# Kernel optimization log

Hardware: AMD Instinct MI355X
Metric: run time of the kernel (lower is better)

The kernel has to match this reference:

```python
import math
import jax
import jax.numpy as jnp
from jax import lax

D_MODEL = 1024
BATCH = 32
SEQ = 256
DEPTH = 2
DEC_BATCH = 8
DEC_SEQ = 2048
PAST_LEN = 256

GRID_W = 64
EPS = 1e-6
N_EVEN = (DEPTH + 1) // 2
N_ODD = DEPTH // 2

SSD_HEADS = 8
SSD_HEAD_DIM = 64
SSD_WIDTH = SSD_HEADS * SSD_HEAD_DIM
SSD_GROUPS = 2
SSD_HPG = SSD_HEADS // SSD_GROUPS
SSD_STATE = 64
SSD_GN = SSD_GROUPS * SSD_STATE
SSD_XBC = SSD_WIDTH + 2 * SSD_GN
SSD_CHUNK = 128
CONV_W = 5

NA_HEADS = 8
NA_HEAD_DIM = 64
NA_WIDTH = NA_HEADS * NA_HEAD_DIM
NA_ROWS = 8
NA_COLS = 16
NA_SCALE = NA_HEAD_DIM ** -0.5
CTX_BLOCK = 128

O_XBC = SSD_WIDTH
O_DT = O_XBC + SSD_XBC
O_Q = O_DT + SSD_HEADS
O_K = O_Q + NA_WIDTH
O_V = O_K + NA_WIDTH
EVEN_IN = O_V + NA_WIDTH
EVEN_MIX = SSD_WIDTH + NA_WIDTH

S5_GROUP_CH = 16
S5_GROUPS = 32
S5_WIDTH = S5_GROUPS * S5_GROUP_CH
S5_STATE = 64

FNET_GROUP_CH = 64
FNET_GROUPS = 8
FNET_WIDTH = FNET_GROUPS * FNET_GROUP_CH
ODD_IN = S5_WIDTH + FNET_WIDTH

FFN_HIDDEN = -(-8 * D_MODEL // (3 * 256)) * 256


def rmsnorm(x, g):
    xf = x.astype(jnp.float32)
    y = xf * lax.rsqrt(jnp.mean(xf * xf, axis=-1, keepdims=True) + EPS)
    return (y * g.astype(jnp.float32)).astype(x.dtype)


def adaln(cond, w, b):
    m = jax.nn.silu(cond) @ w + b
    return jnp.split(m, 6, axis=-1)


def modulate(h, shift, scale):
    return h * (1 + scale[:, None]) + shift[:, None]


def swiglu(h, w1, w3, w2):
    return (jax.nn.silu(h @ w1) * (h @ w3)) @ w2


def dwconv(x, w, bias):
    ch = x.shape[-1]
    y = lax.conv_general_dilated(
        x, w[:, None, :].astype(x.dtype), window_strides=(1,),
        padding=[(CONV_W // 2, CONV_W // 2)],
        dimension_numbers=('NWC', 'WIO', 'NWC'), feature_group_count=ch)
    return y + bias.astype(x.dtype)


def ssd_scan(x, dt, a, bmat, cmat, s0):
    f32 = jnp.float32
    b, L, H, P = x.shape
    N = bmat.shape[-1]
    Q = SSD_CHUNK
    nc = L // Q
    xdt = (x.astype(f32) * dt[..., None]).reshape(b, nc, Q, H, P)
    bc = bmat.astype(f32).reshape(b, nc, Q, H, N)
    cc = cmat.astype(f32).reshape(b, nc, Q, H, N)
    cum = jnp.cumsum((dt * a).reshape(b, nc, Q, H), axis=2)
    causal = jnp.tril(jnp.ones((Q, Q), dtype=bool))[None, None, :, :, None]
    seg = cum[:, :, :, None, :] - cum[:, :, None, :, :]
    decay = jnp.exp(jnp.where(causal, seg, -jnp.inf))
    cb = jnp.einsum('bcihn,bcjhn->bcijh', cc, bc)
    y_diag = jnp.einsum('bcijh,bcjhp->bcihp', cb * decay, xdt)
    to_end = jnp.exp(cum[:, :, -1:, :] - cum)
    chunk_states = jnp.einsum('bcjhn,bcjh,bcjhp->bchpn', bc, to_end, xdt)
    chunk_decay = jnp.exp(cum[:, :, -1, :])

    def step(s, inp):
        cs, cd = inp
        return s * cd[:, :, None, None] + cs, s

    s_final, s_in = lax.scan(
        step, s0.astype(f32),
        (jnp.moveaxis(chunk_states, 1, 0), jnp.moveaxis(chunk_decay, 1, 0)))
    s_in = jnp.moveaxis(s_in, 0, 1)
    y_off = jnp.einsum('bcihn,bchpn,bcih->bcihp', cc, s_in, jnp.exp(cum))
    return (y_diag + y_off).reshape(b, L, H, P), s_final


def ssd_mixer(z, xbc, dt_raw, conv_w, conv_b, a_log, dt_bias, d_skip, norm_g, s0):
    f32 = jnp.float32
    b, L, _ = z.shape
    xbc = jax.nn.silu(dwconv(xbc, conv_w, conv_b))
    xs = xbc[..., :SSD_WIDTH].reshape(b, L, SSD_HEADS, SSD_HEAD_DIM)
    bm = jnp.repeat(
        xbc[..., SSD_WIDTH:SSD_WIDTH + SSD_GN].reshape(b, L, SSD_GROUPS, SSD_STATE),
        SSD_HPG, axis=2)
    cm = jnp.repeat(
        xbc[..., SSD_WIDTH + SSD_GN:].reshape(b, L, SSD_GROUPS, SSD_STATE),
        SSD_HPG, axis=2)
    y = d_skip.astype(f32)[:, None] * xs.astype(f32)
    finals = []
    for d in range(2):
        dt = jax.nn.softplus(dt_raw.astype(f32) + dt_bias[d].astype(f32))
        a = -jnp.exp(a_log[d].astype(f32))
        if d == 0:
            yd, sf = ssd_scan(xs, dt, a, bm, cm, s0[:, 0])
        else:
            yd, sf = ssd_scan(
                jnp.flip(xs, 1), jnp.flip(dt, 1), a,
                jnp.flip(bm, 1), jnp.flip(cm, 1), s0[:, 1])
            yd = jnp.flip(yd, 1)
        y = y + yd
        finals.append(sf)
    y = y.reshape(b, L, SSD_WIDTH) * jax.nn.silu(z.astype(f32))
    y = rmsnorm(y, norm_g)
    return y.astype(z.dtype), jnp.stack(finals, axis=1)


def ctx_attention(q, k, v):
    b, Lc, H, Dh = q.shape
    nb = Lc // CTX_BLOCK
    qb = jnp.moveaxis(q.reshape(b, nb, CTX_BLOCK, H, Dh), 1, 0)

    def blk(qi):
        s = jnp.einsum('bqhd,bkhd->bhqk', qi, k).astype(jnp.float32) * NA_SCALE
        p = jax.nn.softmax(s, axis=-1).astype(v.dtype)
        return jnp.einsum('bhqk,bkhd->bqhd', p, v)

    o = lax.map(blk, qb)
    return jnp.moveaxis(o, 0, 1).reshape(b, Lc, H * Dh)


def latent_na(q, k, v, k_ctx, v_ctx, rpb):
    b, L, H, Dh = q.shape
    rows = L // GRID_W
    kr = min(NA_ROWS, rows)
    qg = q.reshape(b, rows, GRID_W, H, Dh)
    kg = k.reshape(b, rows, GRID_W, H, Dh)
    vg = v.reshape(b, rows, GRID_W, H, Dh)
    col = jnp.arange(GRID_W)
    cs = jnp.clip(col - NA_COLS // 2, 0, GRID_W - NA_COLS)
    col_ok = (col[None, :] >= cs[:, None]) & (col[None, :] < cs[:, None] + NA_COLS)
    dc_idx = jnp.clip(col[None, :] - col[:, None] + NA_COLS - 1, 0, 2 * NA_COLS - 2)
    rpb32 = rpb.astype(jnp.float32)

    def row_block(r):
        rs = jnp.clip(r - kr // 2, 0, rows - kr)
        qr = lax.dynamic_index_in_dim(qg, r, axis=1, keepdims=False)
        kb = lax.dynamic_slice_in_dim(kg, rs, kr, axis=1)
        vb = lax.dynamic_slice_in_dim(vg, rs, kr, axis=1)
        dr_idx = rs + jnp.arange(kr) - r + NA_ROWS - 1
        bias = rpb32[:, dr_idx][:, :, dc_idx]
        s_loc = (jnp.einsum('bqhd,bikhd->bhqik', qr, kb).astype(jnp.float32) * NA_SCALE
                 + jnp.transpose(bias, (0, 2, 1, 3))[None])
        s_loc = jnp.where(col_ok[None, None, :, None, :], s_loc, -jnp.inf)
        s_loc = s_loc.reshape(b, H, GRID_W, kr * GRID_W)
        s_ctx = jnp.einsum('bqhd,bkhd->bhqk', qr, k_ctx).astype(jnp.float32) * NA_SCALE
        p = jax.nn.softmax(jnp.concatenate([s_loc, s_ctx], axis=-1), axis=-1).astype(v.dtype)
        p_loc = p[..., :kr * GRID_W].reshape(b, H, GRID_W, kr, GRID_W)
        return (jnp.einsum('bhqik,bikhd->bqhd', p_loc, vb)
                + jnp.einsum('bhqk,bkhd->bqhd', p[..., kr * GRID_W:], v_ctx))

    o = lax.map(row_block, jnp.arange(rows))
    return jnp.moveaxis(o, 0, 1).reshape(b, L, H * Dh)


def even_project(h, w_in):
    b, L, _ = h.shape
    p = h @ w_in
    heads = lambda t: t.reshape(b, L, NA_HEADS, NA_HEAD_DIM)
    return (p[..., :O_XBC], p[..., O_XBC:O_DT], p[..., O_DT:O_Q],
            heads(p[..., O_Q:O_K]), heads(p[..., O_K:O_V]), heads(p[..., O_V:]))


def even_context(h, w_in, conv_w, conv_b, a_log, dt_bias, d_skip, ssd_g, w_out):
    z, xbc, dt_raw, q, k, v = even_project(h, w_in)
    s0 = jnp.zeros((h.shape[0], 2, SSD_HEADS, SSD_HEAD_DIM, SSD_STATE), jnp.float32)
    y_ssd, st = ssd_mixer(z, xbc, dt_raw, conv_w, conv_b, a_log, dt_bias, d_skip, ssd_g, s0)
    o_na = ctx_attention(q, k, v)
    return jnp.concatenate([y_ssd, o_na.astype(y_ssd.dtype)], axis=-1) @ w_out, k, v, st


def even_latent(h, w_in, conv_w, conv_b, a_log, dt_bias, d_skip, ssd_g, rpb, w_out,
                k_ctx, v_ctx, s0):
    z, xbc, dt_raw, q, k, v = even_project(h, w_in)
    y_ssd, _ = ssd_mixer(z, xbc, dt_raw, conv_w, conv_b, a_log, dt_bias, d_skip, ssd_g, s0)
    o_na = latent_na(q, k, v, k_ctx.astype(k.dtype), v_ctx.astype(v.dtype), rpb)
    return jnp.concatenate([y_ssd, o_na.astype(y_ssd.dtype)], axis=-1) @ w_out


def s5_discretize(lam_re, lam_im, log_step):
    step = jnp.exp(log_step)[:, None]
    mag = jnp.exp(lam_re * step)
    a_re = mag * jnp.cos(lam_im * step)
    a_im = mag * jnp.sin(lam_im * step)
    den = lam_re * lam_re + lam_im * lam_im
    k_re = ((a_re - 1) * lam_re + a_im * lam_im) / den
    k_im = (a_im * lam_re - (a_re - 1) * lam_im) / den
    return a_re, a_im, k_re, k_im


def s5_scan(a_re, a_im, bu_re, bu_im, s0_re, s0_im):
    bu_re = bu_re.at[:, 0].add(a_re * s0_re - a_im * s0_im)
    bu_im = bu_im.at[:, 0].add(a_re * s0_im + a_im * s0_re)
    ar = jnp.broadcast_to(a_re, bu_re.shape)
    ai = jnp.broadcast_to(a_im, bu_im.shape)

    def combine(e1, e2):
        a1r, a1i, b1r, b1i = e1
        a2r, a2i, b2r, b2i = e2
        return (a1r * a2r - a1i * a2i, a1r * a2i + a1i * a2r,
                a2r * b1r - a2i * b1i + b2r, a2r * b1i + a2i * b1r + b2i)

    _, _, xr, xi = lax.associative_scan(combine, (ar, ai, bu_re, bu_im), axis=1)
    return xr, xi


def s5_mixer(u, lam_re, lam_im, log_step, b_re, b_im, c_re, c_im, d_skip, glu_w, glu_b, s0):
    f32 = jnp.float32
    b, L, _ = u.shape
    uf = u.astype(f32)
    ug = uf.reshape(b, L, S5_GROUPS, S5_GROUP_CH)
    br, bi, cr, ci = (t.astype(f32) for t in (b_re, b_im, c_re, c_im))
    s0 = s0.astype(f32)
    y = uf * d_skip.astype(f32)
    finals = []
    for d in range(2):
        a_re, a_im, k_re, k_im = s5_discretize(
            lam_re[d].astype(f32), lam_im[d].astype(f32), log_step[d].astype(f32))
        bb_re = k_re[..., None] * br - k_im[..., None] * bi
        bb_im = k_re[..., None] * bi + k_im[..., None] * br
        ud = ug if d == 0 else jnp.flip(ug, axis=1)
        bu_re = jnp.einsum('blgc,gpc->blgp', ud, bb_re)
        bu_im = jnp.einsum('blgc,gpc->blgp', ud, bb_im)
# ... rest of the reference not shown
```

## Files before the change

### kernel.hip

```cpp
#include <hip/hip_runtime.h>
#include <hip/hip_cooperative_groups.h>
#include <cstdio>
#include <cstdint>
namespace cg = cooperative_groups;

#ifndef MK_MODE
#define MK_MODE 0
#endif

#define LAS __attribute__((address_space(3)))
typedef unsigned short bf16;
typedef short bf16x8 __attribute__((ext_vector_type(8)));
typedef float f32x4 __attribute__((ext_vector_type(4)));
typedef unsigned u32x4 __attribute__((ext_vector_type(4)));
typedef unsigned u32x2 __attribute__((ext_vector_type(2)));

constexpr int D = 1024, TC = 8192, TL = 16384, T = 24576, FF = 2816;
constexpr int PLD = 2816;
constexpr int PZ = 0, PQ = 512, PX = 1024, PK = 1792, PV = 2304;
constexpr int NPH = 20;
constexpr int LDS_BYTES = 147456;
constexpr int SLOT_OFF = LDS_BYTES - 64;
constexpr size_t MiB = 1u << 20;
constexpr size_t WS_CTL = 0, CTL_BYTES = 1048576, WS_BAR = 4096;
constexpr size_t WS_MODV = 64 * 1024;
constexpr size_t WS_RSS = 512 * 1024;
constexpr size_t WS_SW = 249 * MiB;
constexpr size_t WS_DT = 1 * MiB;
constexpr size_t WS_WEVIN = 2 * MiB;
constexpr size_t WS_WEVOUT = 8 * MiB;
constexpr size_t WS_WODIN = 10 * MiB;
constexpr size_t WS_WODOUT = 13 * MiB;
constexpr size_t WS_WGLU = 15 * MiB;
constexpr size_t WS_DFTC = 15 * MiB + 512 * 1024;
constexpr size_t WS_WFUP = 16 * MiB;
constexpr size_t WS_WFDN = 27 * MiB;
constexpr size_t WS_WBS = 33 * MiB;
constexpr size_t WS_WWY = 37 * MiB;
constexpr size_t WS_DFTL = 45 * MiB;
constexpr size_t WS_XC = 33 * MiB;
constexpr size_t WS_R1 = 69 * MiB;
constexpr size_t WS_R2 = 117 * MiB;
constexpr size_t WS_END = 250 * MiB;
constexpr size_t SW0_OFF = 0, SW1_OFF = 9 * 3072, SW2_OFF = SW1_OFF + 9 * 5632, SW3_OFF = SW2_OFF + 9 * 1536;
constexpr size_t R2_A2 = 0, R2_ZTL = 48 * MiB, R2_ZTC = 80 * MiB, R2_G5 = 96 * MiB;
constexpr size_t O_K = 25165824, O_V = 29360128, O_SSD = 33554432, O_S5 = 35651584;

struct Args { const float* in[37]; float* out; unsigned char* ws; int ph_lo, ph_hi; };
typedef const __attribute__((address_space(4))) Args CArgs;
__device__ __forceinline__ CArgs* kargs() { CArgs* p = (CArgs*)__builtin_amdgcn_kernarg_segment_ptr(); asm volatile("" : "+s"(p)); return p; }

__device__ __forceinline__ unsigned f2bf(float f) { unsigned u = __builtin_bit_cast(unsigned, f); return (u + 0x7fffu + ((u >> 16) & 1u)) >> 16; }
__device__ __forceinline__ unsigned pk2(float lo, float hi) { return f2bf(lo) | (f2bf(hi) << 16); }
__device__ __forceinline__ float bflo(unsigned u) { return __builtin_bit_cast(float, u << 16); }
__device__ __forceinline__ float bfhi(unsigned u) { return __builtin_bit_cast(float, u & 0xffff0000u); }
__device__ __forceinline__ unsigned cvt_pk_bf16(float lo, float hi) { unsigned r; asm volatile("v_cvt_pk_bf16_f32 %0, %1, %2" : "=v"(r) : "v"(lo), "v"(hi)); return r; }
__device__ __forceinline__ u32x4 pack8(f32x4 a, f32x4 b) { u32x4 w; w.x = cvt_pk_bf16(a[0], a[1]); w.y = cvt_pk_bf16(a[2], a[3]); w.z = cvt_pk_bf16(b[0], b[1]); w.w = cvt_pk_bf16(b[2], b[3]); return w; }
__device__ __forceinline__ float silu_f(float x) { return x / (1.f + __expf(-x)); }
__device__ __forceinline__ float sigmoid_f(float x) { return 1.f / (1.f + __expf(-x)); }
__device__ __forceinline__ float gelu_tanh(float x) { const float u = 0.7978845608028654f * (x + 0.044715f * x * x * x); const float t = 1.f - 2.f / (__expf(2.f * u) + 1.f); return 0.5f * x * (1.f + t); }
__device__ __forceinline__ float wave_sum(float v) {
#pragma unroll
    for (int o = 1; o < 64; o <<= 1) v += __shfl_xor(v, o);
    return v;
}
__device__ __forceinline__ int mod_row(int row) { return row < TC ? 0 : 1 + ((row - TC) >> 11); }
#define LDS_WAIT() asm volatile("s_waitcnt lgkmcnt(0)" ::: "memory")
__device__ __forceinline__ int opaque_tid() { int t = threadIdx.x; asm volatile("" : "+v"(t)); return t; }
__device__ __forceinline__ f32x4 mma16(bf16x8 a, bf16x8 b, f32x4 c) { return __builtin_amdgcn_mfma_f32_16x16x32_bf16(a, b, c, 0, 0, 0); }
__device__ __forceinline__ bf16x8 ldfrag(const bf16* base, int stride, int lane, int ks) { return *(const bf16x8*)(base + (lane & 15) * stride + ks * 32 + (lane >> 4) * 8); }

// ... 52 lines not shown
                for (int bj = 0; bj < 2; ++bj) f(row0 + ai * HALF + m * 16, colb + bj * HALF, acc[ai][bj][m][0] * rstd + sv[bj][0], acc[ai][bj][m][1] * rstd + sv[bj][1]); }
    }
};
struct EpiResid {
    static constexpr bool PERM = true;
    const float* xp; const float* xs; float* XR; const float* gate; int first; bf16* Hn; const float* gam; const float* scale; float* rss;
    __device__ __forceinline__ void operator()(const f32x4 (&acc)[2][2][4][2], const Unit& u, int wr, int wc, int fr, int fq) const {
        const int row0 = u.pm * BM + wr * 64 + fr, colb = u.pn * BM + wc * 32 + 8 * fq, mr = mod_row(u.pm * BM);
        f32x4 gv[2][2], qv[2][2];
#pragma unroll
        for (int bj = 0; bj < 2; ++bj)
#pragma unroll
            for (int h = 0; h < 2; ++h) { const int c = colb + bj * HALF + 4 * h; gv[bj][h] = *(const f32x4*)(gate + mr * 6144 + c);
                qv[bj][h] = Hn ? *(const f32x4*)(gam + c) * (*(const f32x4*)(scale + mr * 6144 + c) + 1.f) : (f32x4){0.f, 0.f, 0.f, 0.f}; }
#pragma unroll
        for (int am = 0; am < 8; ++am) { const int ai = am >> 2, m = am & 3; const int row = row0 + ai * HALF + m * 16;
            f32x4 bv[2][2];
            { const float* b = first ? (row < TC ? xp + (size_t)row * D : xs + (size_t)(row - TC) * D) : XR + (size_t)row * D;
#pragma unroll
              for (int bj = 0; bj < 2; ++bj) { bv[bj][0] = *(const f32x4*)(b + colb + bj * HALF); bv[bj][1] = *(const f32x4*)(b + colb + bj * HALF + 4); } }
            float ss = 0.f;
#pragma unroll
            for (int bj = 0; bj < 2; ++bj) { const f32x4 o0 = bv[bj][0] + gv[bj][0] * acc[ai][bj][m][0], o1 = bv[bj][1] + gv[bj][1] * acc[ai][bj][m][1];
                float* o = XR + (size_t)row * D + colb + bj * HALF; *(f32x4*)o = o0; *(f32x4*)(o + 4) = o1;
                ss += (o0[0] * o0[0] + o0[1] * o0[1]) + (o0[2] * o0[2] + o0[3] * o0[3]) + (o1[0] * o1[0] + o1[1] * o1[1]) + (o1[2] * o1[2] + o1[3] * o1[3]);
                if (Hn) *(u32x4*)(Hn + (size_t)row * D + colb + bj * HALF) = pack8(o0 * qv[bj][0], o1 * qv[bj][1]); }
            ss += __shfl_xor(ss, 16); ss += __shfl_xor(ss, 32);
            if (fq == 0) atomicAdd(rss + row, ss);
        }
    }
};

template <class Epi, class Sched>
__device__ __forceinline__ void gemm_phase(LAS unsigned char* lds, const Gemm g, const Sched& S, const Epi& E) {
    const int tid = opaque_tid(), wid = __builtin_amdgcn_readfirstlane(tid >> 6), lane = tid & 63, wr = wid >> 2, wc = wid & 3, fr = lane & 15, fq = lane >> 4;
    const int K = g.K, nt = K / BK;
    unsigned voffA[2], voffB[2];
#pragma unroll
    for (int i = 0; i < 2; ++i) { int R, C; stage_rc(tid * 16 + i * 8192, R, C); const int Rb = (R & ~31) + perm32(R & 31);
        voffA[i] = (unsigned)(R * g.lda + C) * 2u; voffB[i] = (unsigned)(Rb * g.ldb + C) * 2u; }
    const size_t kstep = (size_t)(BK * 2);
    const size_t hstepA = (size_t)HALF * g.lda * 2, hstepB = (size_t)HALF * g.ldb * 2;
    const size_t tstepA = 2 * hstepA, tstepB = 2 * hstepB;
// ... 105 lines not shown
    __device__ __forceinline__ void operator()(int row, int col, f32x4 v0, f32x4 v1) const {
        const int g = row / 1536, ch = row - g * 1536, c2 = col & 255, i = c2 >> 4, cc = c2 & 15;
        f32x4 a, b;
#pragma unroll
        for (int e = 0; e < 4; ++e) { a[e] = gelu_tanh(v0[e]); b[e] = gelu_tanh(v1[e]); }
        *(u32x4*)(G5 + (size_t)(ch * 16 + i) * 512 + g * 16 + cc) = pack8(a, b);
    } };
struct EGlu { const bf16* G5; const float* bias; bf16* MIX2;
    __device__ __forceinline__ void operator()(int row, int col, f32x4 v0, f32x4 v1) const {
        const u32x4 gr = *(const u32x4*)(G5 + (size_t)row * 512 + col); const f32x4 b0 = *(const f32x4*)(bias + col), b1 = *(const f32x4*)(bias + col + 4);
        f32x4 a, b;
        a[0] = bflo(gr.x) * sigmoid_f(v0[0] + b0[0]); a[1] = bfhi(gr.x) * sigmoid_f(v0[1] + b0[1]); a[2] = bflo(gr.y) * sigmoid_f(v0[2] + b0[2]); a[3] = bfhi(gr.y) * sigmoid_f(v0[3] + b0[3]);
        b[0] = bflo(gr.z) * sigmoid_f(v1[0] + b1[0]); b[1] = bfhi(gr.z) * sigmoid_f(v1[1] + b1[1]); b[2] = bflo(gr.w) * sigmoid_f(v1[2] + b1[2]); b[3] = bfhi(gr.w) * sigmoid_f(v1[3] + b1[3]);
        *(u32x4*)(MIX2 + (size_t)row * D + col) = pack8(a, b);
    } };
struct EFnetL { bf16* MIX2;
    __device__ __forceinline__ void operator()(int row, int col, f32x4 v0, f32x4 v1) const { const int b = col >> 9, n = col & 511; *(u32x4*)(MIX2 + (size_t)(TC + b * 2048 + row) * D + 512 + n) = pack8(v0, v1); } };
struct EFnetC { bf16* MIX2;
    __device__ __forceinline__ void operator()(int row, int col, f32x4 v0, f32x4 v1) const { const int b = col >> 9, n = col & 511; *(u32x4*)(MIX2 + (size_t)(b * 256 + row) * D + 512 + n) = pack8(v0, v1); } };

__device__ __forceinline__ int evin_dst(int n) {
    if (n < 512) return n;
    if (n < 1280) return n - 512 + PX;
    if (n < 1288) return n - 1280 + 2816;
    if (n < 1800) return n - 1288 + PQ;
    if (n < 2312) return n - 1800 + PK;
    return n - 2312 + PV;
}
template <int MODE> __device__ __forceinline__ int dst_row(int n) {
    if (MODE == 0) return n;
    if (MODE == 1) return evin_dst(n);
    if (MODE == 2) return 8 * (n >> 2) + (n & 3);
// ... 79 lines not shown
            for (int r = 0; r < 9; ++r) { const float s = sc[r * 256 + wave * 32 + u]; ax[r] += s * wx[u]; ay[r] += s * wy[u]; }
#pragma unroll
        for (int r = 0; r < 9; ++r) { red[(wave * 9 + r) * 128 + 2 * lane] = ax[r]; red[(wave * 9 + r) * 128 + 2 * lane + 1] = ay[r]; }
        __syncthreads();
        for (int i = tid; i < 9 * 128; i += 512) { const int r = i >> 7, l = i & 127; float s = kq == 0 ? A.in[9][layer * 6144 + n0 + l] : 0.f;
#pragma unroll
            for (int w = 0; w < 8; ++w) s += red[(w * 9 + r) * 128 + l];
            atomicAdd(((float*)(ws + WS_MODV)) + (layer * 9 + r) * 6144 + n0 + l, s); }
    }
    __syncthreads();
    transpose_all<1>(A.in[16], 1024, 2824, 2824, (bf16*)(ws + WS_WEVIN), scr, gw, NGW, lane);
    transpose_all<0>(A.in[24], 1024, 1024, 1024, (bf16*)(ws + WS_WEVOUT), scr, gw, NGW, lane);
    transpose_all<0>(A.in[25], 1024, 512, 1024, (bf16*)(ws + WS_WODIN), scr, gw, NGW, lane);
    transpose_all<0>(A.in[36], 1024, 1024, 1024, (bf16*)(ws + WS_WODOUT), scr, gw, NGW, lane);
    transpose_all<0>(A.in[34], 512, 512, 512, (bf16*)(ws + WS_WGLU), scr, gw, NGW, lane);
    transpose_all<2>(A.in[12], 1024, 2816, 2816, (bf16*)(ws + WS_WFUP), scr, gw, NGW, lane);
    transpose_all<3>(A.in[13], 1024, 2816, 2816, (bf16*)(ws + WS_WFUP), scr, gw, NGW, lane);
    transpose_all<0>(A.in[14], 2816, 1024, 1024, (bf16*)(ws + WS_WFDN), scr, gw, NGW, lane);
    for (int it = gw; it < 512; it += NGW) fold_item(A.in[25], (bf16*)(ws + WS_WODIN), scr, it, lane);
    { u32x4* z = (u32x4*)(ws + WS_WEVIN + (size_t)2824 * 1024 * 2); const int n16 = 248 * 1024 * 2 / 16; for (int i = gt; i < n16; i += NGT) z[i] = (u32x4){0u, 0u, 0u, 0u}; }
    { bf16* DC = (bf16*)(ws + WS_DFTC); const float sc2 = 0.0625f;
      for (int i = gt; i < 256 * 32; i += NGT) { const int k = i >> 5, l0 = (i & 31) * 8; float c[8], s[8];
#pragma unroll
        for (int e = 0; e < 8; ++e) { const int m = (k * (l0 + e)) & 255; const float x = m * (1.f / 128.f); c[e] = cospif(x) * sc2; s[e] = -sinpif(x) * sc2; }
        u32x4 a, b; a.x = pk2(c[0], c[1]); a.y = pk2(c[2], c[3]); a.z = pk2(c[4], c[5]); a.w = pk2(c[6], c[7]); b.x = pk2(s[0], s[1]); b.y = pk2(s[2], s[3]); b.z = pk2(s[4], s[5]); b.w = pk2(s[6], s[7]);
        *(u32x4*)(DC + (size_t)k * 512 + l0) = a; *(u32x4*)(DC + (size_t)k * 512 + 256 + l0) = b; } }
}

__device__ __forceinline__ void gen_dftl(unsigned char* ws, int vb, int VG) {
    const int gt = vb * 512 + opaque_tid(), NGT = VG * 512;
    bf16* DL = (bf16*)(ws + WS_DFTL); const float sc = 0.02209708691207961f;
    for (int i = gt; i < 2048 * 256; i += NGT) { const int k = i >> 8, l0 = (i & 255) * 8; float c[8], s[8];
#pragma unroll
        for (int e = 0; e < 8; ++e) { const int m = (k * (l0 + e)) & 2047; const float x = m * (1.f / 1024.f); c[e] = cospif(x) * sc; s[e] = -sinpif(x) * sc; }
        u32x4 a, b; a.x = pk2(c[0], c[1]); a.y = pk2(c[2], c[3]); a.z = pk2(c[4], c[5]); a.w = pk2(c[6], c[7]); b.x = pk2(s[0], s[1]); b.y = pk2(s[2], s[3]); b.z = pk2(s[4], s[5]); b.w = pk2(s[6], s[7]);
        *(u32x4*)(DL + (size_t)k * 4096 + l0) = a; *(u32x4*)(DL + (size_t)k * 4096 + 2048 + l0) = b; }
}

__device__ __forceinline__ void gen_s5(CArgs& A, unsigned char* lds, int vb, int VG) {
    const int tid = opaque_tid(); const int gt = vb * 512 + tid, NGT = VG * 512; unsigned char* ws = A.ws;
    { const float* lamr = A.in[26]; const float* lami = A.in[27]; const float* lstep = A.in[28];
      const float* bre = A.in[29]; const float* bim = A.in[30]; const float* cre = A.in[31]; const float* cim = A.in[32]; const float* dsk = A.in[33];
      bf16* WY = (bf16*)(ws + WS_WWY); bf16* BS = (bf16*)(ws + WS_WBS);
      { float* Qr = (float*)lds; float* Qi = Qr + 2048; float* Tt = Qi + 2048;
        for (int item = vb; item < 512; item += VG) {
          const int g = item >> 4, tau = item & 15;
          __syncthreads();
#pragma unroll
          for (int q = 0; q < 4; ++q) { const int e = tid + 512 * q, d = e >> 10, p = (e >> 4) & 63, cp = e & 15;
              const float step = __expf(lstep[d * 32 + g]); const float lre = lamr[(d * 32 + g) * 64 + p], lim = lami[(d * 32 + g) * 64 + p];
              float kr, ki; s5_k(lre, lim, step, kr, ki); float pr, pi; cpow(lre, lim, step, (float)tau, pr, pi);
// ... 162 lines not shown
            if (cgp < 8) { const float dt = dtv[j];
                const float v[8] = {bflo(rw.x) * dt, bfhi(rw.x) * dt, bflo(rw.y) * dt, bfhi(rw.y) * dt, bflo(rw.z) * dt, bfhi(rw.z) * dt, bflo(rw.w) * dt, bfhi(rw.w) * dt};
#pragma unroll
                for (int e = 0; e < 8; ++e) XT[(cgp * 8 + e) * 136 + j] = (bf16)f2bf(v[e]); }
            else if (cgp < 16) { const float te = __expf(cl - cum[j]); const int n0 = (cgp - 8) * 8;
                *(u32x4*)(Bm + j * 72 + n0) = rw;
                const float v[8] = {bflo(rw.x) * te, bfhi(rw.x) * te, bflo(rw.y) * te, bfhi(rw.y) * te, bflo(rw.z) * te, bfhi(rw.z) * te, bflo(rw.w) * te, bfhi(rw.w) * te};
#pragma unroll
                for (int e = 0; e < 8; ++e) BT[(n0 + e) * 136 + j] = (bf16)f2bf(v[e]); }
            else { *(u32x4*)(Cm + j * 72 + (cgp - 16) * 8) = rw; }
        }
        if (c + 1 < nch) SSD_FETCH(c + 1);
        __syncthreads();
        {
            const bf16x8 af0 = ldfrag(Cm + 16 * w * 72, 72, lane, 0), af1 = ldfrag(Cm + 16 * w * 72, 72, lane, 1);
            for (int jt = 0; jt < 8; ++jt) { f32x4 acc = (f32x4){0.f, 0.f, 0.f, 0.f};
                acc = mma16(af0, ldfrag(Bm + 16 * jt * 72, 72, lane, 0), acc); acc = mma16(af1, ldfrag(Bm + 16 * jt * 72, 72, lane, 1), acc);
#pragma unroll
                for (int r = 0; r < 4; ++r) { const int i = 16 * w + 4 * fq + r, j = 16 * jt + fr; float v = (j <= i) ? acc[r] * __expf(cum[i] - cum[j]) : 0.f; if (dir == 0 && i == j) v += Dh / dtv[i]; Mm[i * 136 + j] = (bf16)f2bf(v); } }
        }
        __syncthreads();
        {
            f32x4 yd[4], yo[4];
#pragma unroll
            for (int q = 0; q < 4; ++q) { yd[q] = (f32x4){0.f, 0.f, 0.f, 0.f}; yo[q] = (f32x4){0.f, 0.f, 0.f, 0.f}; }
#pragma unroll
            for (int ks = 0; ks < 4; ++ks) { if (32 * ks <= 16 * w + 15) { const bf16x8 am = ldfrag(Mm + 16 * w * 136, 136, lane, ks);
#pragma unroll
                for (int q = 0; q < 4; ++q) yd[q] = mma16(am, ldfrag(XT + 16 * q * 136, 136, lane, ks), yd[q]); } }
#pragma unroll
            for (int ks = 0; ks < 2; ++ks) { const bf16x8 ac = ldfrag(Cm + 16 * w * 72, 72, lane, ks);
#pragma unroll
                for (int q = 0; q < 4; ++q) yo[q] = mma16(ac, ldfrag(ST + 16 * q * 72, 72, lane, ks), yo[q]); }
#pragma unroll
// ... 212 lines not shown
#define PROJ ((bf16*)(ws + WS_R2))
#define Gb ((bf16*)(ws + WS_R2))
#define MIX2 ((bf16*)(ws + WS_R1))
#define A2 ((bf16*)(ws + WS_R2 + R2_A2))
#define ZTL ((bf16*)(ws + WS_R2 + R2_ZTL))
#define ZTC ((bf16*)(ws + WS_R2 + R2_ZTC))
#define G5 ((bf16*)(ws + WS_R2 + R2_G5))
#define RSS ((float*)(ws + WS_RSS))
#define SWT ((float*)(ws + WS_SW))
#define H2 ((bf16*)(ws + WS_R2 + 84 * MiB))
#define G1 ((bf16*)(ws + WS_R1))
    if (IN(0)) { CArgs& A = *kargs(); unsigned char* ws = A.ws; (void)ws; prologue(A, lds); } SEAM(0);
    if (IN(1)) { CArgs& A = *kargs(); unsigned char* ws = A.ws; (void)ws; normpass0(A.in[0], A.in[1], A.in[10], MODV + 1024, H, RSS);
        const int tid = opaque_tid(); const int gw = bx * 8 + (tid >> 6), NGW = G * 8;
        sw_compute((const bf16*)(ws + WS_WEVIN), 3072, MODV, SWT + SW0_OFF, (float*)lds, gw, NGW);
        sw_compute((const bf16*)(ws + WS_WFUP), 5632, MODV + 3072, SWT + SW1_OFF, (float*)lds, gw, NGW);
        sw_compute((const bf16*)(ws + WS_WODIN), 1536, MODV1, SWT + SW2_OFF, (float*)lds, gw, NGW); } SEAM(1);
    if (IN(2)) { CArgs& A = *kargs(); unsigned char* ws = A.ws; (void)ws; pg8::Gemm g{H, (const bf16*)(ws + WS_WEVIN), 1024, 1024, 1024}; pg8::StaticOrder S; S.init(T, 3072, G, bx);
        pg8::Epi8N<EInProj0> E{{PROJ, (float*)(ws + WS_DT), A.out + O_K, A.out + O_V}, RSS, SWT + SW0_OFF, 3072}; pg8::gemm_phase(ldsl, g, S, E); } SEAM(2);
    if (IN(2)) { CArgs& A = *kargs(); conv_phase(A); } SEAM(2);
    if (IN(3)) { CArgs& A = *kargs(); unsigned char* ws = A.ws; (void)ws;
        unsigned* ctr = (unsigned*)(ws + WS_CTL); volatile int* slot = (volatile int*)(lds + SLOT_OFF);
        for (;;) { __syncthreads(); if (opaque_tid() == 0) *slot = (int)atomicAdd(ctr, 1u); __syncthreads(); const int it = *slot; if (it >= 640) break; ssd_item(A, lds, it); }
        for (;;) { __syncthreads(); if (opaque_tid() == 0) *slot = (int)atomicAdd(ctr + 64, 1u); __syncthreads(); const int it = *slot; if (it >= 1536) break; attn_pair(A, lds, it); }
    } SEAM(3);
    if (IN(4)) { CArgs& A = *kargs(); unsigned char* ws = A.ws; (void)ws; gate_phase((const bf16*)(ws + WS_R1), PROJ, A.in[22]); } SEAM(4);
    if (IN(5)) { CArgs& A = *kargs(); unsigned char* ws = A.ws; (void)ws; pg8::Gemm g{PROJ, (const bf16*)(ws + WS_WEVOUT), 1024, PLD, 1024}; pg8::StaticOrder S; S.init(T, 1024, G, bx);
        pg8::EpiResid E{A.in[0], A.in[1], XR, MODV + 2048, 1, H, A.in[11], MODV + 4096, RSS + T}; pg8::gemm_phase(ldsl, g, S, E);
        if (bx >= 128) gen_dftl(ws, bx - 128, G - 128); } SEAM(5);
    if (IN(7)) { CArgs& A = *kargs(); unsigned char* ws = A.ws; (void)ws; pg8::Gemm g{H, (const bf16*)(ws + WS_WFUP), 1024, 1024, 1024}; pg8::StaticOrder S; S.init(T, 5632, G, bx);
        pg8::Epi8N<ESwiglu> E{{Gb}, RSS + T, SWT + SW1_OFF, 5632}; pg8::gemm_phase(ldsl, g, S, E); } SEAM(7);
    if (IN(8)) { CArgs& A = *kargs(); unsigned char* ws = A.ws; (void)ws; pg8::Gemm g{Gb, (const bf16*)(ws + WS_WFDN), 2816, 2816, 2816}; pg8::StaticOrder S; S.init(T, 1024, G, bx);
        pg8::EpiResid E{A.in[0], A.in[1], XR, MODV + 5120, 0, H, A.in[10] + 1024, MODV1 + 1024, RSS + 2 * T}; pg8::gemm_phase(ldsl, g, S, E);
        if (bx >= 128) gen_s5(A, lds, bx - 128, G - 128); } SEAM(8);
    if (IN(10)) { CArgs& A = *kargs(); unsigned char* ws = A.ws; (void)ws; pg8::Gemm g{H, (const bf16*)(ws + WS_WODIN), 1024, 1024, 1024}; pg8::StaticOrder S; S.init(T, 1536, G, bx);
        pg8::Epi8N<EInProj1> E{{A2, ZTL, ZTC}, RSS + 2 * T, SWT + SW2_OFF, 1536}; pg8::gemm_phase(ldsl, g, S, E); } SEAM(10);
    if (IN(11)) { CArgs& A = *kargs(); unsigned char* ws = A.ws; (void)ws; pg8::Gemm g{A2, (const bf16*)(ws + WS_WBS), 256, 512, 256}; pg8::SchedS5 S{G, bx, 192};
        pg8::Epi8<ESloc> E{{(float*)(ws + WS_R1)}}; pg8::gemm_phase(ldsl, g, S, E); } SEAM(11);
    if (IN(12)) { CArgs& A = *kargs(); unsigned char* ws = A.ws; (void)ws; s5_scan_phase(A);
        __syncthreads();
        const int tid = opaque_tid(); float* scr = (float*)(lds + (tid >> 6) * 17408); const int gw = bx * 8 + (tid >> 6), NGW = G * 8, lane = tid & 63;
        transpose_all<2>(A.in[12] + (size_t)1024 * 2816, 1024, 2816, 2816, (bf16*)(ws + WS_WFUP), scr, gw, NGW, lane);
        transpose_all<3>(A.in[13] + (size_t)1024 * 2816, 1024, 2816, 2816, (bf16*)(ws + WS_WFUP), scr, gw, NGW, lane);
        transpose_all<0>(A.in[14] + (size_t)2816 * 1024, 2816, 1024, 1024, (bf16*)(ws + WS_WFDN), scr, gw, NGW, lane);
        __syncthreads(); } SEAM(12);
    if (IN(13)) { CArgs& A = *kargs(); unsigned char* ws = A.ws; (void)ws;
        { pg8::Gemm g{(const bf16*)(ws + WS_DFTL), ZTL, 4096, 4096, 4096}; pg8::StaticOrder S; S.init(2048, 4096, 128, bx < 128 ? bx : (1 << 30));
          pg8::Epi8<EFnetL> E{{MIX2}}; pg8::gemm_phase(ldsl, g, S, E); }
        { pg8::Gemm g{A2, (const bf16*)(ws + WS_WWY), 512, 512, 512}; pg8::SchedS5 S{128, bx >= 128 ? bx - 128 : (1 << 30), 192};
          pg8::Epi8<EY> E{{G5}}; pg8::gemm_phase(ldsl, g, S, E); }
        { pg8::Gemm g{(const bf16*)(ws + WS_DFTC), ZTC, 512, 512, 512}; pg8::StaticOrder S; S.init(256, 16384, 64, bx >= 192 ? bx - 192 : (1 << 30));
          pg8::Epi8<EFnetC> E{{MIX2}}; pg8::gemm_phase(ldsl, g, S, E); }
    } SEAM(13);
    if (IN(14)) { CArgs& A = *kargs(); unsigned char* ws = A.ws; (void)ws; { pg8::Gemm g{G5, (const bf16*)(ws + WS_WGLU), 512, 512, 512}; pg8::StaticOrder S; S.init(T, 512, G, bx);
        pg8::Epi8<EGlu> E{{G5, A.in[35], MIX2}}; pg8::gemm_phase(ldsl, g, S, E); }
        if (bx >= 192) { const int tid = opaque_tid(); sw_compute((const bf16*)(ws + WS_WFUP), 5632, MODV1 + 3072, SWT + SW3_OFF, (float*)lds, (bx - 192) * 8 + (tid >> 6), (G - 192) * 8); } } SEAM(14);
    if (IN(15)) { CArgs& A = *kargs(); unsigned char* ws = A.ws; (void)ws; pg8::Gemm g{MIX2, (const bf16*)(ws + WS_WODOUT), 1024, 1024, 1024}; pg8::StaticOrder S; S.init(T, 1024, G, bx);
        pg8::EpiResid E{A.in[0], A.in[1], XR, MODV1 + 2048, 0, H2, A.in[11] + 1024, MODV1 + 4096, RSS + 3 * T}; pg8::gemm_phase(ldsl, g, S, E); } SEAM(15);
    if (IN(17)) { CArgs& A = *kargs(); unsigned char* ws = A.ws; (void)ws; pg8::Gemm g{H2, (const bf16*)(ws + WS_WFUP), 1024, 1024, 1024}; pg8::StaticOrder S; S.init(T, 5632, G, bx);
        pg8::Epi8N<ESwiglu> E{{G1}, RSS + 3 * T, SWT + SW3_OFF, 5632}; pg8::gemm_phase(ldsl, g, S, E); } SEAM(17);
    if (IN(18)) { CArgs& A = *kargs(); unsigned char* ws = A.ws; (void)ws; pg8::Gemm g{G1, (const bf16*)(ws + WS_WFDN), 2816, 2816, 2816}; pg8::StaticOrder S; S.init(T, 1024, G, bx);
        pg8::EpiResid E{A.in[0], A.in[1], XR, MODV1 + 5120, 0, (bf16*)nullptr, A.in[15], MODV1, RSS + 4 * T}; pg8::gemm_phase(ldsl, g, S, E); } SEAM(18);
    if (IN(19)) { CArgs& A = *kargs(); unsigned char* ws = A.ws; (void)ws; final_norm_phase(XR, A.in[15], RSS + 4 * T); }
#undef IN
#undef SEAM
#undef XR
#undef MODV
#undef MODV1
#undef H
#undef PROJ
#undef Gb
#undef MIX2
#undef A2
// ... 37 lines not shown
```

Baseline: 2.110 ms.

## Exploit DFT conjugate symmetry for latent FNet and redistribute weight-prep work across phases

The latent FNet DFT GEMM now computes only half the frequency rows (cos and sin halves as two smaller GEMMs into a scratch buffer). A new combine pass rebuilds the full real output from the symmetric pairs, with a separate reduction for the Nyquist row. Weight transposes and sw_compute work move out of the prologue and s5 phase into idle blocks during earlier GEMM phases. The SSD intra-chunk matrix loop now skips upper-triangular tiles, and the residual epilogue batches its loads two rows at a time. The bf16 conversion also changes to the hardware pack instruction without asm volatile. These aim to cut GEMM FLOPs and serial phase time, at the cost of an extra pass and bf16 rounding of intermediate P/Q values.

```diff
diff --git a/kernel.hip b/kernel.hip
--- a/kernel.hip
+++ b/kernel.hip
@@ -38,6 +38,7 @@
 constexpr size_t WS_WBS = 33 * MiB;
 constexpr size_t WS_WWY = 37 * MiB;
 constexpr size_t WS_DFTL = 45 * MiB;
+constexpr size_t WS_PQ = 53 * MiB;
 constexpr size_t WS_XC = 33 * MiB;
 constexpr size_t WS_R1 = 69 * MiB;
 constexpr size_t WS_R2 = 117 * MiB;
@@ -50,11 +51,11 @@
 typedef const __attribute__((address_space(4))) Args CArgs;
 __device__ __forceinline__ CArgs* kargs() { CArgs* p = (CArgs*)__builtin_amdgcn_kernarg_segment_ptr(); asm volatile("" : "+s"(p)); return p; }
 
-__device__ __forceinline__ unsigned f2bf(float f) { unsigned u = __builtin_bit_cast(unsigned, f); return (u + 0x7fffu + ((u >> 16) & 1u)) >> 16; }
-__device__ __forceinline__ unsigned pk2(float lo, float hi) { return f2bf(lo) | (f2bf(hi) << 16); }
+__device__ __forceinline__ unsigned pk2(float lo, float hi) { unsigned r; asm("v_cvt_pk_bf16_f32 %0, %1, %2" : "=v"(r) : "v"(lo), "v"(hi)); return r; }
+__device__ __forceinline__ unsigned f2bf(float f) { return pk2(f, f); }
 __device__ __forceinline__ float bflo(unsigned u) { return __builtin_bit_cast(float, u << 16); }
 __device__ __forceinline__ float bfhi(unsigned u) { return __builtin_bit_cast(float, u & 0xffff0000u); }
-__device__ __forceinline__ unsigned cvt_pk_bf16(float lo, float hi) { unsigned r; asm volatile("v_cvt_pk_bf16_f32 %0, %1, %2" : "=v"(r) : "v"(lo), "v"(hi)); return r; }
+__device__ __forceinline__ unsigned cvt_pk_bf16(float lo, float hi) { return pk2(lo, hi); }
 __device__ __forceinline__ u32x4 pack8(f32x4 a, f32x4 b) { u32x4 w; w.x = cvt_pk_bf16(a[0], a[1]); w.y = cvt_pk_bf16(a[2], a[3]); w.z = cvt_pk_bf16(b[0], b[1]); w.w = cvt_pk_bf16(b[2], b[3]); return w; }
 __device__ __forceinline__ float silu_f(float x) { return x / (1.f + __expf(-x)); }
 __device__ __forceinline__ float sigmoid_f(float x) { return 1.f / (1.f + __expf(-x)); }
@@ -137,19 +138,22 @@
             for (int h = 0; h < 2; ++h) { const int c = colb + bj * HALF + 4 * h; gv[bj][h] = *(const f32x4*)(gate + mr * 6144 + c);
                 qv[bj][h] = Hn ? *(const f32x4*)(gam + c) * (*(const f32x4*)(scale + mr * 6144 + c) + 1.f) : (f32x4){0.f, 0.f, 0.f, 0.f}; }
 #pragma unroll
-        for (int am = 0; am < 8; ++am) { const int ai = am >> 2, m = am & 3; const int row = row0 + ai * HALF + m * 16;
-            f32x4 bv[2][2];
-            { const float* b = first ? (row < TC ? xp + (size_t)row * D : xs + (size_t)(row - TC) * D) : XR + (size_t)row * D;
-#pragma unroll
-              for (int bj = 0; bj < 2; ++bj) { bv[bj][0] = *(const f32x4*)(b + colb + bj * HALF); bv[bj][1] = *(const f32x4*)(b + colb + bj * HALF + 4); } }
-            float ss = 0.f;
-#pragma unroll
-            for (int bj = 0; bj < 2; ++bj) { const f32x4 o0 = bv[bj][0] + gv[bj][0] * acc[ai][bj][m][0], o1 = bv[bj][1] + gv[bj][1] * acc[ai][bj][m][1];
-                float* o = XR + (size_t)row * D + colb + bj * HALF; *(f32x4*)o = o0; *(f32x4*)(o + 4) = o1;
-                ss += (o0[0] * o0[0] + o0[1] * o0[1]) + (o0[2] * o0[2] + o0[3] * o0[3]) + (o1[0] * o1[0] + o1[1] * o1[1]) + (o1[2] * o1[2] + o1[3] * o1[3]);
-                if (Hn) *(u32x4*)(Hn + (size_t)row * D + colb + bj * HALF) = pack8(o0 * qv[bj][0], o1 * qv[bj][1]); }
-            ss += __shfl_xor(ss, 16); ss += __shfl_xor(ss, 32);
-            if (fq == 0) atomicAdd(rss + row, ss);
+        for (int am = 0; am < 4; ++am) { const int ai = am >> 1, mb = (am & 1) * 2;
+            f32x4 bv[2][2][2];
+#pragma unroll
+            for (int mm = 0; mm < 2; ++mm) { const int row = row0 + ai * HALF + (mb + mm) * 16;
+                const float* b = first ? (row < TC ? xp + (size_t)row * D : xs + (size_t)(row - TC) * D) : XR + (size_t)row * D;
+#pragma unroll
+                for (int bj = 0; bj < 2; ++bj) { bv[mm][bj][0] = *(const f32x4*)(b + colb + bj * HALF); bv[mm][bj][1] = *(const f32x4*)(b + colb + bj * HALF + 4); } }
+#pragma unroll
+            for (int mm = 0; mm < 2; ++mm) { const int m = mb + mm; const int row = row0 + ai * HALF + m * 16; float ss = 0.f;
+#pragma unroll
+                for (int bj = 0; bj < 2; ++bj) { const f32x4 o0 = bv[mm][bj][0] + gv[bj][0] * acc[ai][bj][m][0], o1 = bv[mm][bj][1] + gv[bj][1] * acc[ai][bj][m][1];
+                    float* o = XR + (size_t)row * D + colb + bj * HALF; *(f32x4*)o = o0; *(f32x4*)(o + 4) = o1;
+                    ss += (o0[0] * o0[0] + o0[1] * o0[1]) + (o0[2] * o0[2] + o0[3] * o0[3]) + (o1[0] * o1[0] + o1[1] * o1[1]) + (o1[2] * o1[2] + o1[3] * o1[3]);
+                    if (Hn) *(u32x4*)(Hn + (size_t)row * D + colb + bj * HALF) = pack8(o0 * qv[bj][0], o1 * qv[bj][1]); }
+                ss += __shfl_xor(ss, 16); ss += __shfl_xor(ss, 32);
+                if (fq == 0) atomicAdd(rss + row, ss); }
         }
     }
 };
@@ -285,8 +289,8 @@
         b[0] = bflo(gr.z) * sigmoid_f(v1[0] + b1[0]); b[1] = bfhi(gr.z) * sigmoid_f(v1[1] + b1[1]); b[2] = bflo(gr.w) * sigmoid_f(v1[2] + b1[2]); b[3] = bfhi(gr.w) * sigmoid_f(v1[3] + b1[3]);
         *(u32x4*)(MIX2 + (size_t)row * D + col) = pack8(a, b);
     } };
-struct EFnetL { bf16* MIX2;
-    __device__ __forceinline__ void operator()(int row, int col, f32x4 v0, f32x4 v1) const { const int b = col >> 9, n = col & 511; *(u32x4*)(MIX2 + (size_t)(TC + b * 2048 + row) * D + 512 + n) = pack8(v0, v1); } };
+struct EFnetL { bf16* PQ;
+    __device__ __forceinline__ void operator()(int row, int col, f32x4 v0, f32x4 v1) const { *(u32x4*)(PQ + (size_t)row * 4096 + (col & 4095)) = pack8(v0, v1); } };
 struct EFnetC { bf16* MIX2;
     __device__ __forceinline__ void operator()(int row, int col, f32x4 v0, f32x4 v1) const { const int b = col >> 9, n = col & 511; *(u32x4*)(MIX2 + (size_t)(b * 256 + row) * D + 512 + n) = pack8(v0, v1); } };
 
@@ -396,9 +400,6 @@
     transpose_all<0>(A.in[25], 1024, 512, 1024, (bf16*)(ws + WS_WODIN), scr, gw, NGW, lane);
     transpose_all<0>(A.in[36], 1024, 1024, 1024, (bf16*)(ws + WS_WODOUT), scr, gw, NGW, lane);
     transpose_all<0>(A.in[34], 512, 512, 512, (bf16*)(ws + WS_WGLU), scr, gw, NGW, lane);
-    transpose_all<2>(A.in[12], 1024, 2816, 2816, (bf16*)(ws + WS_WFUP), scr, gw, NGW, lane);
-    transpose_all<3>(A.in[13], 1024, 2816, 2816, (bf16*)(ws + WS_WFUP), scr, gw, NGW, lane);
-    transpose_all<0>(A.in[14], 2816, 1024, 1024, (bf16*)(ws + WS_WFDN), scr, gw, NGW, lane);
     for (int it = gw; it < 512; it += NGW) fold_item(A.in[25], (bf16*)(ws + WS_WODIN), scr, it, lane);
     { u32x4* z = (u32x4*)(ws + WS_WEVIN + (size_t)2824 * 1024 * 2); const int n16 = 248 * 1024 * 2 / 16; for (int i = gt; i < n16; i += NGT) z[i] = (u32x4){0u, 0u, 0u, 0u}; }
     { bf16* DC = (bf16*)(ws + WS_DFTC); const float sc2 = 0.0625f;
@@ -412,11 +413,28 @@
 __device__ __forceinline__ void gen_dftl(unsigned char* ws, int vb, int VG) {
     const int gt = vb * 512 + opaque_tid(), NGT = VG * 512;
     bf16* DL = (bf16*)(ws + WS_DFTL); const float sc = 0.02209708691207961f;
-    for (int i = gt; i < 2048 * 256; i += NGT) { const int k = i >> 8, l0 = (i & 255) * 8; float c[8], s[8];
-#pragma unroll
-        for (int e = 0; e < 8; ++e) { const int m = (k * (l0 + e)) & 2047; const float x = m * (1.f / 1024.f); c[e] = cospif(x) * sc; s[e] = -sinpif(x) * sc; }
+    for (int i = gt; i < 1024 * 256; i += NGT) { const int k = i >> 8, l0 = (i & 255) * 8; float c[8], s[8];
+#pragma unroll
+        for (int e = 0; e < 8; ++e) { const int m = (k * (l0 + e)) & 2047; const float x = m * (1.f / 1024.f); c[e] = cospif(x) * sc; s[e] = sinpif(x) * sc; }
         u32x4 a, b; a.x = pk2(c[0], c[1]); a.y = pk2(c[2], c[3]); a.z = pk2(c[4], c[5]); a.w = pk2(c[6], c[7]); b.x = pk2(s[0], s[1]); b.y = pk2(s[2], s[3]); b.z = pk2(s[4], s[5]); b.w = pk2(s[6], s[7]);
-        *(u32x4*)(DL + (size_t)k * 4096 + l0) = a; *(u32x4*)(DL + (size_t)k * 4096 + 2048 + l0) = b; }
+        *(u32x4*)(DL + (size_t)k * 2048 + l0) = a; *(u32x4*)(DL + (size_t)(1024 + k) * 2048 + l0) = b; }
+}
+__device__ __forceinline__ void fnet_combine(unsigned char* ws, int vb, int VG) {
+    const int tid = opaque_tid(); const int gt = vb * 512 + tid, NGT = VG * 512;
+    const bf16* PQ = (const bf16*)(ws + WS_PQ); bf16* MIX2 = (bf16*)(ws + WS_R1); const bf16* ZTL = (const bf16*)(ws + WS_R2 + R2_ZTL);
+    for (int i = gt; i < 1024 * 512; i += NGT) { const int k = i >> 9, c0 = (i & 511) * 8, b = c0 >> 9, n = c0 & 511;
+        const u32x4 p = *(const u32x4*)(PQ + (size_t)k * 4096 + c0), q = *(const u32x4*)(PQ + (size_t)(1024 + k) * 4096 + c0);
+        const f32x4 p0 = {bflo(p.x), bfhi(p.x), bflo(p.y), bfhi(p.y)}, p1 = {bflo(p.z), bfhi(p.z), bflo(p.w), bfhi(p.w)};
+        const f32x4 q0 = {bflo(q.x), bfhi(q.x), bflo(q.y), bfhi(q.y)}, q1 = {bflo(q.z), bfhi(q.z), bflo(q.w), bfhi(q.w)};
+        *(u32x4*)(MIX2 + (size_t)(TC + b * 2048 + k) * D + 512 + n) = pack8(p0 - q0, p1 - q1);
+        if (k > 0) *(u32x4*)(MIX2 + (size_t)(TC + b * 2048 + 2048 - k) * D + 512 + n) = pack8(p0 + q0, p1 + q1); }
+    const int lane = tid & 63, gw = vb * 8 + (tid >> 6), NGW = VG * 8;
+    for (int col = gw; col < 4096; col += NGW) { const bf16* xr = ZTL + (size_t)col * 4096; float s = 0.f;
+#pragma unroll
+        for (int j = 0; j < 4; ++j) { const u32x4 v = *(const u32x4*)(xr + 8 * lane + 512 * j);
+            s += (bflo(v.x) - bfhi(v.x)) + (bflo(v.y) - bfhi(v.y)) + (bflo(v.z) - bfhi(v.z)) + (bflo(v.w) - bfhi(v.w)); }
+        s = wave_sum(s) * 0.02209708691207961f;
+        if (lane == 0) { const int b = col >> 9, n = col & 511; MIX2[(size_t)(TC + b * 2048 + 1024) * D + 512 + n] = (bf16)f2bf(s); } }
 }
 
 __device__ __forceinline__ void gen_s5(CArgs& A, unsigned char* lds, int vb, int VG) {
@@ -609,10 +627,15 @@
         __syncthreads();
         {
             const bf16x8 af0 = ldfrag(Cm + 16 * w * 72, 72, lane, 0), af1 = ldfrag(Cm + 16 * w * 72, 72, lane, 1);
-            for (int jt = 0; jt < 8; ++jt) { f32x4 acc = (f32x4){0.f, 0.f, 0.f, 0.f};
+            float dsk[4], cmi[4];
+#pragma unroll
+            for (int r = 0; r < 4; ++r) { const int i = 16 * w + 4 * fq + r; dsk[r] = dir == 0 ? Dh / dtv[i] : 0.f; cmi[r] = cum[i]; }
+            const int jtmax = w | 1;
+            for (int jt = 0; jt <= jtmax; ++jt) { f32x4 acc = (f32x4){0.f, 0.f, 0.f, 0.f};
                 acc = mma16(af0, ldfrag(Bm + 16 * jt * 72, 72, lane, 0), acc); acc = mma16(af1, ldfrag(Bm + 16 * jt * 72, 72, lane, 1), acc);
-#pragma unroll
-                for (int r = 0; r < 4; ++r) { const int i = 16 * w + 4 * fq + r, j = 16 * jt + fr; float v = (j <= i) ? acc[r] * __expf(cum[i] - cum[j]) : 0.f; if (dir == 0 && i == j) v += Dh / dtv[i]; Mm[i * 136 + j] = (bf16)f2bf(v); } }
+                const int j = 16 * jt + fr; const float cmj = cum[j];
+#pragma unroll
+                for (int r = 0; r < 4; ++r) { const int i = 16 * w + 4 * fq + r; float v = (j <= i) ? acc[r] * __expf(cmi[r] - cmj) : 0.f; if (i == j) v += dsk[r]; Mm[i * 136 + j] = (bf16)f2bf(v); } }
         }
         __syncthreads();
         {
@@ -855,10 +878,12 @@
     if (IN(1)) { CArgs& A = *kargs(); unsigned char* ws = A.ws; (void)ws; normpass0(A.in[0], A.in[1], A.in[10], MODV + 1024, H, RSS);
         const int tid = opaque_tid(); const int gw = bx * 8 + (tid >> 6), NGW = G * 8;
         sw_compute((const bf16*)(ws + WS_WEVIN), 3072, MODV, SWT + SW0_OFF, (float*)lds, gw, NGW);
-        sw_compute((const bf16*)(ws + WS_WFUP), 5632, MODV + 3072, SWT + SW1_OFF, (float*)lds, gw, NGW);
         sw_compute((const bf16*)(ws + WS_WODIN), 1536, MODV1, SWT + SW2_OFF, (float*)lds, gw, NGW); } SEAM(1);
     if (IN(2)) { CArgs& A = *kargs(); unsigned char* ws = A.ws; (void)ws; pg8::Gemm g{H, (const bf16*)(ws + WS_WEVIN), 1024, 1024, 1024}; pg8::StaticOrder S; S.init(T, 3072, G, bx);
-        pg8::Epi8N<EInProj0> E{{PROJ, (float*)(ws + WS_DT), A.out + O_K, A.out + O_V}, RSS, SWT + SW0_OFF, 3072}; pg8::gemm_phase(ldsl, g, S, E); } SEAM(2);
+        pg8::Epi8N<EInProj0> E{{PROJ, (float*)(ws + WS_DT), A.out + O_K, A.out + O_V}, RSS, SWT + SW0_OFF, 3072}; pg8::gemm_phase(ldsl, g, S, E);
+        if (bx >= 128) { const int tid = opaque_tid(); float* scr = (float*)(lds + (tid >> 6) * 17408); const int gw = (bx - 128) * 8 + (tid >> 6), NGW = (G - 128) * 8, lane = tid & 63;
+            transpose_all<2>(A.in[12], 1024, 2816, 2816, (bf16*)(ws + WS_WFUP), scr, gw, NGW, lane);
+            transpose_all<3>(A.in[13], 1024, 2816, 2816, (bf16*)(ws + WS_WFUP), scr, gw, NGW, lane); } } SEAM(2);
     if (IN(2)) { CArgs& A = *kargs(); conv_phase(A); } SEAM(2);
     if (IN(3)) { CArgs& A = *kargs(); unsigned char* ws = A.ws; (void)ws;
         unsigned* ctr = (unsigned*)(ws + WS_CTL); volatile int* slot = (volatile int*)(lds + SLOT_OFF);
@@ -867,13 +892,21 @@
     } SEAM(3);
     if (IN(4)) { CArgs& A = *kargs(); unsigned char* ws = A.ws; (void)ws; gate_phase((const bf16*)(ws + WS_R1), PROJ, A.in[22]); } SEAM(4);
     if (IN(5)) { CArgs& A = *kargs(); unsigned char* ws = A.ws; (void)ws; pg8::Gemm g{PROJ, (const bf16*)(ws + WS_WEVOUT), 1024, PLD, 1024}; pg8::StaticOrder S; S.init(T, 1024, G, bx);
-        pg8::EpiResid E{A.in[0], A.in[1], XR, MODV + 2048, 1, H, A.in[11], MODV + 4096, RSS + T}; pg8::gemm_phase(ldsl, g, S, E);
-        if (bx >= 128) gen_dftl(ws, bx - 128, G - 128); } SEAM(5);
+        pg8::EpiResid E{A.in[0], A.in[1], XR, MODV + 2048, 1, H, A.in[11], MODV + 4096, RSS + T};
+        if (bx >= 128) { gen_dftl(ws, bx - 128, G - 128);
+            const int tid = opaque_tid(); float* scr = (float*)(lds + (tid >> 6) * 17408); const int gw = (bx - 128) * 8 + (tid >> 6), NGW = (G - 128) * 8, lane = tid & 63;
+            transpose_all<0>(A.in[14], 2816, 1024, 1024, (bf16*)(ws + WS_WFDN), scr, gw, NGW, lane);
+            sw_compute((const bf16*)(ws + WS_WFUP), 5632, MODV + 3072, SWT + SW1_OFF, (float*)lds, gw, NGW); }
+        pg8::gemm_phase(ldsl, g, S, E); } SEAM(5);
     if (IN(7)) { CArgs& A = *kargs(); unsigned char* ws = A.ws; (void)ws; pg8::Gemm g{H, (const bf16*)(ws + WS_WFUP), 1024, 1024, 1024}; pg8::StaticOrder S; S.init(T, 5632, G, bx);
         pg8::Epi8N<ESwiglu> E{{Gb}, RSS + T, SWT + SW1_OFF, 5632}; pg8::gemm_phase(ldsl, g, S, E); } SEAM(7);
     if (IN(8)) { CArgs& A = *kargs(); unsigned char* ws = A.ws; (void)ws; pg8::Gemm g{Gb, (const bf16*)(ws + WS_WFDN), 2816, 2816, 2816}; pg8::StaticOrder S; S.init(T, 1024, G, bx);
-        pg8::EpiResid E{A.in[0], A.in[1], XR, MODV + 5120, 0, H, A.in[10] + 1024, MODV1 + 1024, RSS + 2 * T}; pg8::gemm_phase(ldsl, g, S, E);
-        if (bx >= 128) gen_s5(A, lds, bx - 128, G - 128); } SEAM(8);
+        pg8::EpiResid E{A.in[0], A.in[1], XR, MODV + 5120, 0, H, A.in[10] + 1024, MODV1 + 1024, RSS + 2 * T};
+        if (bx >= 128) { gen_s5(A, lds, bx - 128, G - 128); __syncthreads();
+            const int tid = opaque_tid(); float* scr = (float*)(lds + (tid >> 6) * 17408); const int gw = (bx - 128) * 8 + (tid >> 6), NGW = (G - 128) * 8, lane = tid & 63;
+            transpose_all<2>(A.in[12] + (size_t)1024 * 2816, 1024, 2816, 2816, (bf16*)(ws + WS_WFUP), scr, gw, NGW, lane);
+            transpose_all<3>(A.in[13] + (size_t)1024 * 2816, 1024, 2816, 2816, (bf16*)(ws + WS_WFUP), scr, gw, NGW, lane); __syncthreads(); }
+        pg8::gemm_phase(ldsl, g, S, E); } SEAM(8);
     if (IN(10)) { CArgs& A = *kargs(); unsigned char* ws = A.ws; (void)ws; pg8::Gemm g{H, (const bf16*)(ws + WS_WODIN), 1024, 1024, 1024}; pg8::StaticOrder S; S.init(T, 1536, G, bx);
         pg8::Epi8N<EInProj1> E{{A2, ZTL, ZTC}, RSS + 2 * T, SWT + SW2_OFF, 1536}; pg8::gemm_phase(ldsl, g, S, E); } SEAM(10);
     if (IN(11)) { CArgs& A = *kargs(); unsigned char* ws = A.ws; (void)ws; pg8::Gemm g{A2, (const bf16*)(ws + WS_WBS), 256, 512, 256}; pg8::SchedS5 S{G, bx, 192};
@@ -881,13 +914,13 @@
     if (IN(12)) { CArgs& A = *kargs(); unsigned char* ws = A.ws; (void)ws; s5_scan_phase(A);
         __syncthreads();
         const int tid = opaque_tid(); float* scr = (float*)(lds + (tid >> 6) * 17408); const int gw = bx * 8 + (tid >> 6), NGW = G * 8, lane = tid & 63;
-        transpose_all<2>(A.in[12] + (size_t)1024 * 2816, 1024, 2816, 2816, (bf16*)(ws + WS_WFUP), scr, gw, NGW, lane);
-        transpose_all<3>(A.in[13] + (size_t)1024 * 2816, 1024, 2816, 2816, (bf16*)(ws + WS_WFUP), scr, gw, NGW, lane);
         transpose_all<0>(A.in[14] + (size_t)2816 * 1024, 2816, 1024, 1024, (bf16*)(ws + WS_WFDN), scr, gw, NGW, lane);
         __syncthreads(); } SEAM(12);
     if (IN(13)) { CArgs& A = *kargs(); unsigned char* ws = A.ws; (void)ws;
-        { pg8::Gemm g{(const bf16*)(ws + WS_DFTL), ZTL, 4096, 4096, 4096}; pg8::StaticOrder S; S.init(2048, 4096, 128, bx < 128 ? bx : (1 << 30));
-          pg8::Epi8<EFnetL> E{{MIX2}}; pg8::gemm_phase(ldsl, g, S, E); }
+        { pg8::Gemm g{(const bf16*)(ws + WS_DFTL), ZTL, 2048, 2048, 4096}; pg8::StaticOrder S; S.init(1024, 4096, 64, bx < 64 ? bx : (1 << 30));
+          pg8::Epi8<EFnetL> E{{(bf16*)(ws + WS_PQ)}}; pg8::gemm_phase(ldsl, g, S, E); }
+        { pg8::Gemm g{(const bf16*)(ws + WS_DFTL) + (size_t)1024 * 2048, ZTL + 2048, 2048, 2048, 4096}; pg8::StaticOrder S; S.init(1024, 4096, 64, (bx >= 64 && bx < 128) ? bx - 64 : (1 << 30));
+          pg8::Epi8<EFnetL> E{{(bf16*)(ws + WS_PQ) + (size_t)1024 * 4096}}; pg8::gemm_phase(ldsl, g, S, E); }
         { pg8::Gemm g{A2, (const bf16*)(ws + WS_WWY), 512, 512, 512}; pg8::SchedS5 S{128, bx >= 128 ? bx - 128 : (1 << 30), 192};
           pg8::Epi8<EY> E{{G5}}; pg8::gemm_phase(ldsl, g, S, E); }
         { pg8::Gemm g{(const bf16*)(ws + WS_DFTC), ZTC, 512, 512, 512}; pg8::StaticOrder S; S.init(256, 16384, 64, bx >= 192 ? bx - 192 : (1 << 30));
@@ -895,9 +928,11 @@
     } SEAM(13);
     if (IN(14)) { CArgs& A = *kargs(); unsigned char* ws = A.ws; (void)ws; { pg8::Gemm g{G5, (const bf16*)(ws + WS_WGLU), 512, 512, 512}; pg8::StaticOrder S; S.init(T, 512, G, bx);
         pg8::Epi8<EGlu> E{{G5, A.in[35], MIX2}}; pg8::gemm_phase(ldsl, g, S, E); }
-        if (bx >= 192) { const int tid = opaque_tid(); sw_compute((const bf16*)(ws + WS_WFUP), 5632, MODV1 + 3072, SWT + SW3_OFF, (float*)lds, (bx - 192) * 8 + (tid >> 6), (G - 192) * 8); } } SEAM(14);
+        if (bx >= 192) fnet_combine(ws, bx - 192, G - 192); } SEAM(14);
     if (IN(15)) { CArgs& A = *kargs(); unsigned char* ws = A.ws; (void)ws; pg8::Gemm g{MIX2, (const bf16*)(ws + WS_WODOUT), 1024, 1024, 1024}; pg8::StaticOrder S; S.init(T, 1024, G, bx);
-        pg8::EpiResid E{A.in[0], A.in[1], XR, MODV1 + 2048, 0, H2, A.in[11] + 1024, MODV1 + 4096, RSS + 3 * T}; pg8::gemm_phase(ldsl, g, S, E); } SEAM(15);
+        pg8::EpiResid E{A.in[0], A.in[1], XR, MODV1 + 2048, 0, H2, A.in[11] + 1024, MODV1 + 4096, RSS + 3 * T};
+        if (bx >= 128) { const int tid = opaque_tid(); sw_compute((const bf16*)(ws + WS_WFUP), 5632, MODV1 + 3072, SWT + SW3_OFF, (float*)lds, (bx - 128) * 8 + (tid >> 6), (G - 128) * 8); }
+        pg8::gemm_phase(ldsl, g, S, E); } SEAM(15);
     if (IN(17)) { CArgs& A = *kargs(); unsigned char* ws = A.ws; (void)ws; pg8::Gemm g{H2, (const bf16*)(ws + WS_WFUP), 1024, 1024, 1024}; pg8::StaticOrder S; S.init(T, 5632, G, bx);
         pg8::Epi8N<ESwiglu> E{{G1}, RSS + 3 * T, SWT + SW3_OFF, 5632}; pg8::gemm_phase(ldsl, g, S, E); } SEAM(17);
     if (IN(18)) { CArgs& A = *kargs(); unsigned char* ws = A.ws; (void)ws; pg8::Gemm g{G1, (const bf16*)(ws + WS_WFDN), 2816, 2816, 2816}; pg8::StaticOrder S; S.init(T, 1024, G, bx);
```

After: 1.965 ms. -6.9%, faster.
